# Optimization experiments

Measured on AMD Instinct MI355X. Metric: run time of the kernel, lower is better.

Reference implementation:

```python
"""Two consecutive layers of a conditioned hybrid decoder trunk with parallel head groups (Hymba-style).

Each layer: adaLN-modulated pre-RMSNorm -> ONE combined input projection whose columns are split among
four token-mixer head groups (short gated conv, stick-breaking attention, MoBA block-sparse attention with
QK-norm + rotary, Conformer convolution module) -> concatenation -> ONE output projection -> gated residual;
then adaLN-modulated pre-RMSNorm -> squared-ReLU MLP -> gated residual. All mixers are causal.

Inputs:
  x          (BATCH, SEQ, D_MODEL) float32   residual stream
  c          (BATCH, D_MODEL)      float32   per-sequence conditioning vector
  positions  (BATCH, SEQ)          int32     absolute positions (rotary)
  per-layer parameters stacked on a leading DEPTH axis
Output:
  (BATCH, SEQ, D_MODEL)
"""
import math
import jax, jax.numpy as jnp
from jax import lax

D_MODEL = 1024
BATCH = 8
SEQ = 8192
DEPTH = 2

N_MIXERS = 4
GROUP_WIDTH = D_MODEL // N_MIXERS
MIX_WIDTH = N_MIXERS * GROUP_WIDTH
HEAD_DIM = 64
N_HEADS = GROUP_WIDTH // HEAD_DIM
IN_WIDTH = 11 * GROUP_WIDTH
SHORT_CONV_WIDTH = 3
CONFORMER_CONV_WIDTH = 31
SB_Q_BLOCK = 128
MOBA_BLOCK = 256
MOBA_TOPK = 3
MOBA_Q_CHUNK = 64
ROPE_THETA = 10000.0
D_FF = 4 * D_MODEL
EPS = 1e-6


def rms_norm(x, g):
    xf = x.astype(jnp.float32)
    y = xf * lax.rsqrt(jnp.mean(xf * xf, axis=-1, keepdims=True) + EPS)
    return (y * g.astype(jnp.float32)).astype(x.dtype)


def layer_norm(x, g, b):
    xf = x.astype(jnp.float32)
    mu = jnp.mean(xf, axis=-1, keepdims=True)
    var = jnp.mean(jnp.square(xf - mu), axis=-1, keepdims=True)
    y = (xf - mu) * lax.rsqrt(var + EPS)
    return (y * g.astype(jnp.float32) + b.astype(jnp.float32)).astype(x.dtype)


def causal_depthwise_conv(x, w):
    k = w.shape[0]
    ch = x.shape[-1]
    return lax.conv_general_dilated(
        x, w.astype(x.dtype)[:, None, :], window_strides=(1,), padding=[(k - 1, 0)],
        dimension_numbers=('NWC', 'WIO', 'NWC'), feature_group_count=ch)


def to_heads(t):
    b, s, _ = t.shape
    return t.reshape(b, s, N_HEADS, HEAD_DIM).transpose(0, 2, 1, 3)


def from_heads(t):
    b, h, s, d = t.shape
    return t.transpose(0, 2, 1, 3).reshape(b, s, h * d)


def apply_rope(t, positions):
    half = HEAD_DIM // 2
    inv_freq = jnp.exp(-math.log(ROPE_THETA) * jnp.arange(half, dtype=jnp.float32) / half)
    ang = positions.astype(jnp.float32)[:, None, :, None] * inv_freq
    cos, sin = jnp.cos(ang), jnp.sin(ang)
    tf = t.astype(jnp.float32)
    t1, t2 = tf[..., :half], tf[..., half:]
    return jnp.concatenate([t1 * cos - t2 * sin, t2 * cos + t1 * sin], axis=-1).astype(t.dtype)


def stick_breaking_attention(q, k, v):
    b, h, s, d = q.shape
    nq = s // SB_Q_BLOCK
    scale = 1.0 / math.sqrt(d)
    q_blocks = q.reshape(b, h, nq, SB_Q_BLOCK, d).transpose(2, 0, 1, 3, 4)
    starts = jnp.arange(nq, dtype=jnp.int32) * SB_Q_BLOCK
    kf = k.astype(jnp.float32)
    vf = v.astype(jnp.float32)
    kpos = jnp.arange(s, dtype=jnp.int32)

    def block(args):
        qi, start = args
        z = jnp.einsum('bhqd,bhkd->bhqk', qi.astype(jnp.float32), kf) * scale
        qpos = start + jnp.arange(SB_Q_BLOCK, dtype=jnp.int32)
        mask = kpos[None, :] < qpos[:, None]
        log_1mb = jnp.where(mask, jax.nn.log_sigmoid(-z), 0.0)
        suffix = lax.cumsum(log_1mb, axis=3, reverse=True) - log_1mb
        a = jnp.where(mask, jnp.exp(jax.nn.log_sigmoid(z) + suffix), 0.0)
        return jnp.einsum('bhqk,bhkd->bhqd', a, vf)

    out = lax.map(block, (q_blocks, starts))
    return out.transpose(1, 2, 0, 3, 4).reshape(b, h, s, d).astype(q.dtype)


def moba_attention(q, k, v):
    b, h, s, d = q.shape
    nb = -(-s // MOBA_BLOCK)
    pad = nb * MOBA_BLOCK - s
    kp = jnp.pad(k, ((0, 0), (0, 0), (0, pad), (0, 0)))
    vp = jnp.pad(v, ((0, 0), (0, 0), (0, pad), (0, 0)))
    k_blocks = kp.reshape(b, h, nb, MOBA_BLOCK, d)
    v_blocks = vp.reshape(b, h, nb, MOBA_BLOCK, d)
    k_mean = jnp.mean(k_blocks.astype(jnp.float32), axis=3)
    topk = min(MOBA_TOPK, nb)
    scale = 1.0 / math.sqrt(d)
    nq = s // MOBA_Q_CHUNK
    q_chunks = q.reshape(b, h, nq, MOBA_Q_CHUNK, d).transpose(2, 0, 1, 3, 4)
    starts = jnp.arange(nq, dtype=jnp.int32) * MOBA_Q_CHUNK
    bidx = jnp.arange(b)[:, None, None, None]
    hidx = jnp.arange(h)[None, :, None, None]
    block_ids = jnp.arange(nb, dtype=jnp.int32)

    def chunk(args):
        qi, start = args
        qf = qi.astype(jnp.float32)
        own = start // MOBA_BLOCK
        gate = jnp.einsum('bhqd,bhnd->bhqn', qf, k_mean)
        gate = jnp.where(block_ids < own, gate, -jnp.inf)
        _, idx = lax.top_k(gate, topk)
        sel_valid = jnp.arange(topk, dtype=jnp.int32) < own
        kg = k_blocks[bidx, hidx, idx].astype(jnp.float32)
        vg = v_blocks[bidx, hidx, idx].astype(jnp.float32)
        s_sel = jnp.einsum('bhqd,bhqnkd->bhqnk', qf, kg) * scale
        s_sel = jnp.where(sel_valid[:, None], s_sel, -jnp.inf)
        s_sel = s_sel.reshape(b, h, MOBA_Q_CHUNK, topk * MOBA_BLOCK)
        k_own = lax.dynamic_slice_in_dim(kp, own * MOBA_BLOCK, MOBA_BLOCK, axis=2).astype(jnp.float32)
        v_own = lax.dynamic_slice_in_dim(vp, own * MOBA_BLOCK, MOBA_BLOCK, axis=2).astype(jnp.float32)
        s_own = jnp.einsum('bhqd,bhkd->bhqk', qf, k_own) * scale
        qpos = start + jnp.arange(MOBA_Q_CHUNK, dtype=jnp.int32)
        kpos = own * MOBA_BLOCK + jnp.arange(MOBA_BLOCK, dtype=jnp.int32)
        s_own = jnp.where(kpos[None, :] <= qpos[:, None], s_own, -jnp.inf)
        p = jax.nn.softmax(jnp.concatenate([s_sel, s_own], axis=-1), axis=-1)
        p_sel, p_own = p[..., :topk * MOBA_BLOCK], p[..., topk * MOBA_BLOCK:]
        vg = vg.reshape(b, h, MOBA_Q_CHUNK, topk * MOBA_BLOCK, d)
        return (jnp.einsum('bhqm,bhqmd->bhqd', p_sel, vg)
                + jnp.einsum('bhqk,bhkd->bhqd', p_own, v_own))

    out = lax.map(chunk, (q_chunks, starts))
    return out.transpose(1, 2, 0, 3, 4).reshape(b, h, s, d).astype(q.dtype)


def qk_norm(t, g):
    return rms_norm(t, g)


def hybrid_layer(x, c_act, positions, w_ada, b_ada, g_norm1, w_in, w_sconv, w_cconv, b_cconv,
                 g_cln, b_cln, g_q, g_k, w_out, g_norm2, w_mlp1, w_mlp2):
    G = GROUP_WIDTH
    mod = (c_act @ w_ada + b_ada)[:, None, :]
    shift1, scale1, gate1, shift2, scale2, gate2 = jnp.split(mod, 6, axis=-1)

    hcur = rms_norm(x, g_norm1) * (1.0 + scale1) + shift1
    proj = hcur @ w_in
    sc_b, sc_c, sc_h = proj[..., 0:G], proj[..., G:2 * G], proj[..., 2 * G:3 * G]
    sb_q, sb_k, sb_v = proj[..., 3 * G:4 * G], proj[..., 4 * G:5 * G], proj[..., 5 * G:6 * G]
    mb_q, mb_k, mb_v = proj[..., 6 * G:7 * G], proj[..., 7 * G:8 * G], proj[..., 8 * G:9 * G]
    cf_a, cf_g = proj[..., 9 * G:10 * G], proj[..., 10 * G:11 * G]

    y_a = sc_b * causal_depthwise_conv(sc_c * sc_h, w_sconv)
    y_b = from_heads(stick_breaking_attention(to_heads(sb_q), to_heads(sb_k), to_heads(sb_v)))
    q = apply_rope(qk_norm(to_heads(mb_q), g_q), positions)
    k = apply_rope(qk_norm(to_heads(mb_k), g_k), positions)
    y_c = from_heads(moba_attention(q, k, to_heads(mb_v)))
    u = cf_a * jax.nn.sigmoid(cf_g)
    u = causal_depthwise_conv(u, w_cconv) + b_cconv
    y_d = jax.nn.silu(layer_norm(u, g_cln, b_cln))

    mix = jnp.concatenate([y_a, y_b, y_c, y_d], axis=-1) @ w_out
    x = x + gate1 * mix

    h2 = rms_norm(x, g_norm2) * (1.0 + scale2) + shift2
    f = jnp.square(jax.nn.relu(h2 @ w_mlp1)) @ w_mlp2
    return x + gate2 * f


def setup_inputs(seed: int = 0) -> dict:
    key = jax.random.key(seed)
    ks = jax.random.split(key, 18)
    nrm = jax.random.normal
    f32 = jnp.float32
    G = GROUP_WIDTH
    x = nrm(ks[0], (BATCH, SEQ, D_MODEL), f32)
    c = nrm(ks[1], (BATCH, D_MODEL), f32)
    offsets = jax.random.randint(ks[2], (BATCH, 1), 0, 4096, dtype=jnp.int32)
    positions = (offsets + jnp.arange(SEQ, dtype=jnp.int32)[None, :]).astype(jnp.int32)
    w_ada = nrm(ks[3], (DEPTH, D_MODEL, 6 * D_MODEL), f32) * (0.5 * D_MODEL ** -0.5)
    b_ada = 0.02 * nrm(ks[4], (DEPTH, 6 * D_MODEL), f32)
    g_norm1 = 1.0 + 0.05 * nrm(ks[5], (DEPTH, D_MODEL), f32)
    w_in = nrm(ks[6], (DEPTH, D_MODEL, IN_WIDTH), f32) * D_MODEL ** -0.5
    w_sconv = nrm(ks[7], (DEPTH, SHORT_CONV_WIDTH, G), f32) * SHORT_CONV_WIDTH ** -0.5
    w_cconv = nrm(ks[8], (DEPTH, CONFORMER_CONV_WIDTH, G), f32) * CONFORMER_CONV_WIDTH ** -0.5
    b_cconv = 0.02 * nrm(ks[9], (DEPTH, G), f32)
    g_cln = 1.0 + 0.05 * nrm(ks[10], (DEPTH, G), f32)
    b_cln = 0.02 * nrm(ks[11], (DEPTH, G), f32)
    g_q = 1.0 + 0.05 * nrm(ks[12], (DEPTH, HEAD_DIM), f32)
    g_k = 1.0 + 0.05 * nrm(ks[13], (DEPTH, HEAD_DIM), f32)
    w_out = nrm(ks[14], (DEPTH, MIX_WIDTH, D_MODEL), f32) * MIX_WIDTH ** -0.5
    g_norm2 = 1.0 + 0.05 * nrm(ks[15], (DEPTH, D_MODEL), f32)
    w_mlp1 = nrm(ks[16], (DEPTH, D_MODEL, D_FF), f32) * D_MODEL ** -0.5
    w_mlp2 = nrm(ks[17], (DEPTH, D_FF, D_MODEL), f32) * D_FF ** -0.5
    return {'x': x, 'c': c, 'positions': positions, 'w_ada': w_ada, 'b_ada': b_ada,
            'g_norm1': g_norm1, 'w_in': w_in, 'w_sconv': w_sconv, 'w_cconv': w_cconv,
            'b_cconv': b_cconv, 'g_cln': g_cln, 'b_cln': b_cln, 'g_q': g_q, 'g_k': g_k,
            'w_out': w_out, 'g_norm2': g_norm2, 'w_mlp1': w_mlp1, 'w_mlp2': w_mlp2}


def reference(x, c, positions, w_ada, b_ada, g_norm1, w_in, w_sconv, w_cconv, b_cconv,
              g_cln, b_cln, g_q, g_k, w_out, g_norm2, w_mlp1, w_mlp2):
    c_act = jax.nn.silu(c)
    for l in range(DEPTH):
        x = hybrid_layer(x, c_act, positions, w_ada[l], b_ada[l], g_norm1[l], w_in[l],
                         w_sconv[l], w_cconv[l], b_cconv[l], g_cln[l], b_cln[l],
                         g_q[l], g_k[l], w_out[l], g_norm2[l], w_mlp1[l], w_mlp2[l])
    return x
```

## Files before the change

kernel.hip:

```cpp
#include <hip/hip_runtime.h>
#include <hip/hip_cooperative_groups.h>
#include <cstdio>
#include <cstdint>
namespace cg = cooperative_groups;
namespace pg8 {
#define PG8_LAS __attribute__((address_space(3)))
typedef unsigned short bf16_t;
typedef short bf16x8 __attribute__((ext_vector_type(8)));
typedef float f32x4 __attribute__((ext_vector_type(4)));
typedef unsigned u32x4 __attribute__((ext_vector_type(4)));
constexpr int BM = 256, BK = 64, HALF = 128, HTB = HALF * BK * 2  , STAGE_BYTES = 8 * HTB, NXCD = 8, WGM = 8;

__host__ __device__ __forceinline__ int lds_byte(int r, int c) { const int st = (r >> 4) * 2 + (c >> 5), rr = r & 15, cc = c & 31, ob = rr * 64 + cc * 2; return st * 1024 + (ob ^ (((ob >> 9) & 1) << 5)); }
__host__ __device__ __forceinline__ void stage_rc(int b, int& R, int& C) { const int st = b / 1024, sb = b % 1024, swz = sb ^ (((sb >> 9) & 1) << 5); R = (st >> 1) * 16 + swz / 64; C = (st & 1) * 32 + (swz % 64) / 2; }
__host__ __device__ __forceinline__ int perm32(int rho) { const int n = rho >> 4, i = rho & 15; return 8 * (i >> 2) + 4 * n + (i & 3); }

struct Unit { int pm, pn; };
struct Gemm { const bf16_t* A; const bf16_t* Bt; int M, N, K; };

struct StaticOrder {
    int nM, nN, nwg, G, c;
    __host__ __device__ void init(int M, int N, int G_, int c_) { nM = M / BM; nN = N / BM; nwg = nM * nN; G = G_; c = c_; }
    __host__ __device__ bool next(int i, Unit& u) const {
        const long L = (long)i * G + c; if (L >= nwg) return false;
// ... 122 lines not shown
    if constexpr (SP2) {
        PG8_STAGE(PG8_SB(0, 0), cB, voffB); PG8_STAGE(PG8_SB(0, 1), cB + hstep, voffB); PG8_STAGE(PG8_SA(0, 0), cA, voffA); PG8_STAGE(PG8_SA(0, 1), cA + hstep, voffA);
        if (wr == 1) PG8_BAR;
        PG8_WAIT_V(2); PG8_BAR;
        PG8_STAGE(PG8_SB(1, 0), cB + kstep, voffB); PG8_STAGE(PG8_SA(1, 0), cA + kstep, voffA); PG8_STAGE(PG8_SB(1, 1), cB + hstep + kstep, voffB);
        PG8_WAIT_V(6); PG8_BAR;
    } else {
        PG8_STAGE(PG8_SB(0, 0), cB, voffB); PG8_STAGE(PG8_SA(0, 0), cA, voffA); PG8_STAGE(PG8_SB(0, 1), cB + hstep, voffB); PG8_STAGE(PG8_SA(0, 1), cA + hstep, voffA);
        if (wr == 1) PG8_BAR;
        PG8_WAIT_V(4); PG8_BAR;
        PG8_STAGE(PG8_SB(1, 0), cB + kstep, voffB); PG8_STAGE(PG8_SA(1, 0), cA + kstep, voffA); PG8_STAGE(PG8_SB(1, 1), cB + hstep + kstep, voffB);
        PG8_WAIT_V(6); PG8_BAR;
    }
    for (;;) {
        const bool has_next = S.next(ui + 1, nxt);
        const char* nA = has_next ? (const char*)g.A + (size_t)nxt.pm * tstep : cA; const char* nB = has_next ? (const char*)g.Bt + (size_t)nxt.pn * tstep : cB;
        for (int t = 0; t < nt; t += 2) {
            const bool last = (t == nt - 2);
            const char* a1 = cA + (size_t)(t + 1) * kstep;
            const char* a2 = last ? nA : cA + (size_t)(t + 2) * kstep; const char* b2 = last ? nB : cB + (size_t)(t + 2) * kstep;
            const char* a3 = a2 + kstep; const char* b3 = b2 + kstep;
            if (last && has_next) S.a_ready(nxt);
            if constexpr (SP2) {
            PG8_LDB(B0, 0, 0); PG8_LDB(B1, 0, 1); PG8_SCHED; PG8_LDA(At, 0, 0); PG8_STAGE(PG8_SA(1, 1), a1 + hstep, voffA);
            PG8_WAIT_V(8); PG8_WAIT_L(0); PG8_BAR; PG8_MMA(0, 0, At, B0); PG8_MMA(0, 1, At, B1); PG8_BAR; PG8_SCHED;
            PG8_LDA(At, 0, 1); PG8_STAGE(PG8_SB(0, 0), b2, voffB); PG8_STAGE(PG8_SB(0, 1), b2 + hstep, voffB); PG8_STAGE(PG8_SA(0, 0), a2, voffA);
            PG8_WAIT_V(8); PG8_WAIT_L(0); PG8_BAR; PG8_MMA(1, 0, At, B0); PG8_MMA(1, 1, At, B1); PG8_BAR; PG8_SCHED;
            PG8_LDB(B0, 1, 0); PG8_LDB(B1, 1, 1); PG8_SCHED; PG8_LDA(At, 1, 0); PG8_STAGE(PG8_SA(0, 1), a2 + hstep, voffA);
            PG8_WAIT_V(8); PG8_WAIT_L(0); PG8_BAR; PG8_MMA(0, 0, At, B0); PG8_MMA(0, 1, At, B1); PG8_BAR; PG8_SCHED;
            PG8_LDA(At, 1, 1); PG8_STAGE(PG8_SB(1, 0), b3, voffB); PG8_STAGE(PG8_SB(1, 1), b3 + hstep, voffB); PG8_STAGE(PG8_SA(1, 0), a3, voffA);
            PG8_WAIT_V(8); PG8_WAIT_L(0); PG8_BAR; PG8_MMA(1, 0, At, B0); PG8_MMA(1, 1, At, B1); PG8_BAR; PG8_SCHED;
            } else {
            PG8_LDB(B0, 0, 0); PG8_SCHED; PG8_LDA(At, 0, 0); PG8_STAGE(PG8_SA(1, 1), a1 + hstep, voffA);
            PG8_WAIT_L(8); PG8_BAR; PG8_WAIT_L(0); PG8_MMA(0, 0, At, B0); PG8_BAR; PG8_SCHED;
            PG8_LDB(B1, 0, 1); PG8_STAGE(PG8_SB(0, 0), b2, voffB);
            PG8_BAR; PG8_WAIT_L(0); PG8_MMA(0, 1, At, B1); PG8_BAR;
            PG8_LDA(At, 0, 1); PG8_STAGE(PG8_SA(0, 0), a2, voffA);
            PG8_BAR; PG8_WAIT_L(0); PG8_MMA(1, 0, At, B0); PG8_BAR; PG8_SCHED;
            PG8_STAGE(PG8_SB(0, 1), b2 + hstep, voffB);
            PG8_WAIT_V(6); PG8_BAR; PG8_MMA(1, 1, At, B1); PG8_BAR;
            PG8_LDB(B0, 1, 0); PG8_SCHED; PG8_LDA(At, 1, 0); PG8_STAGE(PG8_SA(0, 1), a2 + hstep, voffA);
            PG8_WAIT_L(8); PG8_BAR; PG8_WAIT_L(0); PG8_MMA(0, 0, At, B0); PG8_BAR; PG8_SCHED;
            PG8_LDB(B1, 1, 1); PG8_STAGE(PG8_SB(1, 0), b3, voffB);
            PG8_BAR; PG8_WAIT_L(0); PG8_MMA(0, 1, At, B1); PG8_BAR;
            PG8_LDA(At, 1, 1); PG8_STAGE(PG8_SA(1, 0), a3, voffA);
            PG8_BAR; PG8_WAIT_L(0); PG8_MMA(1, 0, At, B0); PG8_BAR; PG8_SCHED;
            PG8_STAGE(PG8_SB(1, 1), b3 + hstep, voffB);
            PG8_WAIT_V(6); PG8_BAR; PG8_MMA(1, 1, At, B1); PG8_BAR;
            }
        }
        if constexpr (ALIGN_EPI) { if (wr == 0) PG8_BAR; }
        if constexpr (!Epi::AFTER_DRAIN) { E(acc, cur, wr, wc, fr, fq); S.done(cur); }
        if (!has_next) break;
#pragma unroll
        for (int a = 0; a < 2; ++a)
#pragma unroll
            for (int b = 0; b < 2; ++b)
#pragma unroll
                for (int m = 0; m < 4; ++m)
#pragma unroll
                    for (int n = 0; n < 2; ++n) acc[a][b][m][n] = (f32x4){0.f, 0.f, 0.f, 0.f};
        cur = nxt; cA = nA; cB = nB; ++ui;
        if constexpr (ALIGN_EPI) { if (wr == 1) PG8_BAR; }
    }
    PG8_WAIT_V(0);
    if constexpr (!ALIGN_EPI) { if (wr == 0) PG8_BAR; }
    PG8_BAR;
    if constexpr (Epi::AFTER_DRAIN) { E.fused(acc, cur, wr, wc, fr, fq, lds, wid, lane); S.done(cur); }
#undef PG8_SA
#undef PG8_SB
#undef PG8_STAGE
#undef PG8_LDA
#undef PG8_LDB
#undef PG8_MMA
#undef PG8_WAIT_V
#undef PG8_WAIT_L
#undef PG8_BAR
#undef PG8_SCHED
}
}

constexpr int NB = 8, SEQ = 8192, DM = 1024, MTOK = NB * SEQ, INW = 2816, FF = 4096, NWAVES = 8;
constexpr size_t MiB = 1u << 20;
constexpr size_t WS_MOD = 0, WS_KMEAN = 512 * 1024;
constexpr size_t WS_WIN = 2 * MiB, WS_WOUT = 14 * MiB, WS_W1 = 18 * MiB, WS_W2 = 34 * MiB;
constexpr size_t WS_VTSB = 50 * MiB, WS_VTMB = 82 * MiB;
constexpr size_t WS_XN = 128 * MiB, WS_Y = 256 * MiB, WS_PROJ = 384 * MiB;
constexpr size_t WS_POUT = WS_XN;
constexpr size_t WS_PML = 896 * MiB, WS_QM = 904 * MiB, WS_SQ = 906 * MiB, WS_END = 908 * MiB;
constexpr int LDS_BYTES = 135168;
constexpr int N_PHASES = 21;

typedef unsigned short bf16;
typedef short bf16x8 __attribute__((ext_vector_type(8)));
typedef float f32x4 __attribute__((ext_vector_type(4)));
typedef float f32x2 __attribute__((ext_vector_type(2)));
typedef float f32x16 __attribute__((ext_vector_type(16)));
typedef unsigned u32x4 __attribute__((ext_vector_type(4)));
typedef unsigned u32x2 __attribute__((ext_vector_type(2)));
typedef __bf16 bf16x2_t __attribute__((ext_vector_type(2)));
#define LAS __attribute__((address_space(3)))
__device__ __forceinline__ unsigned pk2(float lo, float hi) { f32x2 v = {lo, hi}; bf16x2_t b = __builtin_convertvector(v, bf16x2_t); return __builtin_bit_cast(unsigned, b); }
__device__ __forceinline__ float bflo(unsigned w) { return __uint_as_float(w << 16); }
__device__ __forceinline__ float bfhi(unsigned w) { return __uint_as_float(w & 0xffff0000u); }
__device__ __forceinline__ void unpack8(const u32x4 w, float (&f)[8]) {
    f[0] = bflo(w.x); f[1] = bfhi(w.x); f[2] = bflo(w.y); f[3] = bfhi(w.y); f[4] = bflo(w.z); f[5] = bfhi(w.z); f[6] = bflo(w.w); f[7] = bfhi(w.w); }
__device__ __forceinline__ u32x4 pack8(const float (&f)[8]) { u32x4 w; w.x = pk2(f[0], f[1]); w.y = pk2(f[2], f[3]); w.z = pk2(f[4], f[5]); w.w = pk2(f[6], f[7]); return w; }
__device__ __forceinline__ float wave_sum(float v) {
#pragma unroll
    for (int o = 1; o < 64; o <<= 1) v += __shfl_xor(v, o);
    return v;
}
__device__ __forceinline__ float ex2(float x) { return __builtin_amdgcn_exp2f(x); }
__device__ __forceinline__ float lg2(float x) { return __builtin_amdgcn_logf(x); }

struct Args { const float* in[18]; float* out; unsigned char* ws; int ph_lo, ph_hi; };

__device__ __forceinline__ void p0_transpose_item(const float* W, int K, int N, bf16* WT, LAS float* scr, int item, int lane) {
    const int nblk = N / 32, kb = item / nblk, nb = item % nblk, k0 = 64 * kb, n0 = 32 * nb;
#pragma unroll 8
    for (int i = 0; i < 32; ++i) { const int kk = 2 * i + (lane >> 5); scr[kk * 33 + (lane & 31)] = W[(size_t)(k0 + kk) * N + n0 + (lane & 31)]; }
    asm volatile("s_waitcnt lgkmcnt(0)" ::: "memory");
    const int c = lane & 7;
#pragma unroll
    for (int j = 0; j < 4; ++j) { const int n = (lane >> 3) + 8 * j; const LAS float* s = scr + (8 * c) * 33 + n;
        u32x4 o; o.x = pk2(s[0 * 33], s[1 * 33]); o.y = pk2(s[2 * 33], s[3 * 33]); o.z = pk2(s[4 * 33], s[5 * 33]); o.w = pk2(s[6 * 33], s[7 * 33]);
        *(u32x4*)(WT + (size_t)(n0 + n) * K + k0 + 8 * c) = o; }
    asm volatile("s_waitcnt lgkmcnt(0)" ::: "memory");
}

__device__ __forceinline__ void p0_prologue(const Args& a, unsigned char* lds, int tid, int lane, int wave, int bx, int G) {
    {
        float* cact = (float*)lds;
        float* red = (float*)(lds + 32768);
        const float* c = a.in[1]; const float* w_ada = a.in[3]; const float* b_ada = a.in[4];
        float* mod = (float*)(a.ws + WS_MOD);
        if (bx < 192) { for (int i = tid; i < 8192; i += 512) { const float v = c[i]; cact[i] = v / (1.f + __expf(-v)); } }
        __syncthreads();
        for (int it = bx; it < 192; it += G) {
            const int l = it / 96, cgp = it % 96;
            const float* W = w_ada + (size_t)l * 1024 * 6144 + cgp * 64 + lane;
            float acc[8];
#pragma unroll
            for (int b = 0; b < 8; ++b) acc[b] = 0.f;
            for (int k = wave * 128; k < wave * 128 + 128; k += 4) {
                const float w0 = W[(size_t)k * 6144], w1 = W[(size_t)(k + 1) * 6144], w2 = W[(size_t)(k + 2) * 6144], w3 = W[(size_t)(k + 3) * 6144];
#pragma unroll
                for (int b = 0; b < 8; ++b) { const f32x4 cv = *(const f32x4*)(cact + b * 1024 + k); acc[b] += cv.x * w0 + cv.y * w1 + cv.z * w2 + cv.w * w3; }
            }
#pragma unroll
            for (int b = 0; b < 8; ++b) red[(wave * 8 + b) * 64 + lane] = acc[b];
            __syncthreads();
            { const int b = tid >> 6, j = tid & 63; float s = 0.f;
#pragma unroll
              for (int w = 0; w < 8; ++w) s += red[(w * 8 + b) * 64 + j];
              mod[(size_t)(l * 8 + b) * 6144 + cgp * 64 + j] = s + b_ada[l * 6144 + cgp * 64 + j]; }
            __syncthreads();
        }
        __syncthreads();
    }
    {
        LAS float* scr = (LAS float*)((LAS unsigned char*)lds + wave * 16384);
        const int gw = bx * NWAVES + wave, NGW = G * NWAVES;
        constexpr int I_IN = (DM / 64) * (INW / 32), I_OUT = (DM / 64) * (DM / 32), I_1 = (DM / 64) * (FF / 32), I_2 = (FF / 64) * (DM / 32);
        constexpr int PER_L = I_IN + I_OUT + I_1 + I_2;
        for (int it = gw; it < 2 * PER_L; it += NGW) {
// ... 236 lines not shown
    for (int kk = 0; kk < 4; ++kk) s = MFMA32(kf[kk], qf[kk], s);
    if (MODE == 2) {
#pragma unroll
        for (int r = 0; r < 16; ++r) if (kidx(r, hi) > ql) s[r] = NEG;
    }
    float tm = s[0];
#pragma unroll
    for (int r = 1; r < 16; ++r) tm = fmaxf(tm, s[r]);
    tm = fmaxf(tm, __shfl_xor(tm, 32));
    tm = sel ? tm : NEG;
    if (__any(tm > mref + 16.f)) { const float mn = fmaxf(mref, tm), al = ex2(mref - mn); lsum *= al; o[0] *= al; o[1] *= al; mref = mn; }
    const float me = sel ? mref : INFINITY;
    float p[16];
#pragma unroll
    for (int r = 0; r < 16; ++r) { p[r] = ex2(s[r] - me); lsum += p[r]; }
    pv_acc(o, vf, p);
}
__device__ __forceinline__ unsigned topk_mask(const float* km, const bf16x8 (&qf)[4], int own, int lane) {
    const int hi = lane >> 5;
    f32x16 g = {};
#pragma unroll
    for (int kk = 0; kk < 4; ++kk) { const float* kp = km + (lane & 31) * 64 + 16 * kk + 8 * hi; const f32x4 x0 = *(const f32x4*)kp, x1 = *(const f32x4*)(kp + 4);
        u32x4 wh; wh.x = pk2(x0.x, x0.y); wh.y = pk2(x0.z, x0.w); wh.z = pk2(x1.x, x1.y); wh.w = pk2(x1.z, x1.w);
        u32x4 wl; wl.x = pk2(x0.x - bflo(wh.x), x0.y - bfhi(wh.x)); wl.y = pk2(x0.z - bflo(wh.y), x0.w - bfhi(wh.y)); wl.z = pk2(x1.x - bflo(wh.z), x1.y - bfhi(wh.z)); wl.w = pk2(x1.z - bflo(wh.w), x1.w - bfhi(wh.w));
        g = MFMA32(__builtin_bit_cast(bf16x8, wh), qf[kk], g); g = MFMA32(__builtin_bit_cast(bf16x8, wl), qf[kk], g); }
    float gv[16];
#pragma unroll
    for (int r = 0; r < 16; ++r) gv[r] = (crow(r, hi) < own) ? g[r] : NEG;
    unsigned mask = 0u;
#pragma unroll
    for (int round = 0; round < 3; ++round) {
        float bm = gv[0]; int bi = crow(0, hi);
#pragma unroll
        for (int r = 1; r < 16; ++r) if (gv[r] > bm) { bm = gv[r]; bi = crow(r, hi); }
        const float pm = __shfl_xor(bm, 32); const int pi = __shfl_xor(bi, 32);
        const bool takep = (pm > bm) || (pm == bm && pi < bi);
        const float cm = takep ? pm : bm; const int ci = takep ? pi : bi;
        if (cm > -1e29f) mask |= 1u << ci;
#pragma unroll
        for (int r = 0; r < 16; ++r) if (crow(r, hi) == ci) gv[r] = NEG;
    }
    return mask;
}
__device__ __forceinline__ void moba_select(const bf16* proj, const float* kmean, unsigned* QM, unsigned long long* SQ, int bh, int chunk, int lane) {
    const int b = bh >> 2, h = bh & 3, qstart = chunk * 64, own = chunk >> 2;
    const bf16* Qb = proj + (size_t)b * SEQ * INW + 1536 + h * 64;
    unsigned m0 = 0u, m1 = 0u;
    if (own > 0) { bf16x8 q0[4], q1[4]; load_q(q0, Qb + (size_t)qstart * INW, lane); load_q(q1, Qb + (size_t)(qstart + 32) * INW, lane);
        m0 = topk_mask(kmean + (size_t)bh * 32 * 64, q0, own, lane); m1 = topk_mask(kmean + (size_t)bh * 32 * 64, q1, own, lane); }
    if (lane < 32) { QM[(size_t)bh * SEQ + qstart + lane] = m0; QM[(size_t)bh * SEQ + qstart + 32 + lane] = m1; }
    unsigned long long mine = 0ull;
#pragma unroll
    for (int n = 0; n < 32; ++n) { const unsigned long long b0 = __ballot((m0 >> n) & 1u) & 0xffffffffull, b1 = __ballot((m1 >> n) & 1u) & 0xffffffffull; const unsigned long long v = b0 | (b1 << 32); if (lane == n) mine = v; }
    if (lane < 32) SQ[((size_t)bh * 128 + chunk) * 32 + lane] = mine;
}
__device__ __forceinline__ int select_nth(unsigned long long m, int r) {
    int pos = 0; unsigned w = (unsigned)m; int c = __popc(w);
    if (r >= c) { r -= c; w = (unsigned)(m >> 32); pos = 32; }
    c = __popc(w & 0xffffu); if (r >= c) { r -= c; w >>= 16; pos += 16; }
    c = __popc(w & 0xffu); if (r >= c) { r -= c; w >>= 8; pos += 8; }
    c = __popc(w & 0xfu); if (r >= c) { r -= c; w >>= 4; pos += 4; }
    c = __popc(w & 3u); if (r >= c) { r -= c; w >>= 2; pos += 2; }
    if (r >= (int)(w & 1u)) pos += 1;
    return pos;
}
__device__ __forceinline__ void moba_past(const bf16* proj, const bf16* vt, const unsigned* QM, const unsigned long long* SQ, bf16* POUT, f32x2* PML, int bh, int w, int lane) {
    const int b = bh >> 2, h = bh & 3, hi = lane >> 5, ql = lane & 31;
    const bf16* Qb = proj + (size_t)b * SEQ * INW + 1536 + h * 64;
    const bf16* Kb = proj + (size_t)b * SEQ * INW + 1792 + h * 64;
    const bf16* VTb = vt + (size_t)bh * 64 * SEQ;
    const unsigned long long* sq = SQ + (size_t)bh * 128 * 32;
    int gbase = 0;
    for (int n = 0; n < 31; ++n) {
        const int c0 = 2 * lane;
        const unsigned long long m0 = (c0 >= 4 * (n + 1)) ? sq[c0 * 32 + n] : 0ull;
        const unsigned long long m1 = (c0 + 1 >= 4 * (n + 1)) ? sq[(c0 + 1) * 32 + n] : 0ull;
        const int cA = __popcll(m0), tot = cA + __popcll(m1);
        int incl = tot;
#pragma unroll
        for (int o = 1; o < 64; o <<= 1) { const int t = __shfl_up(incl, o); if (lane >= o) incl += t; }
        const int ex = incl - tot, T = __builtin_amdgcn_readlane(incl, 63);
        const int ntile = (T + 31) >> 5;
        for (int k = (w - gbase) & 63; k < ntile; k += 64) {
            const int p = 32 * k + ql;
            unsigned long long cand = __ballot(tot > 0 && ex < 32 * k + 32 && ex + tot > 32 * k);
            int qidx = (n + 1) * 256;
            while (cand) {
                const int j = __ffsll((long long)cand) - 1; cand &= cand - 1ull;
                const int exj = __builtin_amdgcn_readlane(ex, j), totj = __builtin_amdgcn_readlane(tot, j), cAj = __builtin_amdgcn_readlane(cA, j);
                const unsigned m0lo = __builtin_amdgcn_readlane((unsigned)m0, j), m0hi = __builtin_amdgcn_readlane((unsigned)(m0 >> 32), j);
                const unsigned m1lo = __builtin_amdgcn_readlane((unsigned)m1, j), m1hi = __builtin_amdgcn_readlane((unsigned)(m1 >> 32), j);
                if (p >= exj && p < exj + totj) { int r = p - exj; unsigned long long mm = ((unsigned long long)m0hi << 32) | m0lo; int ch = 2 * j;
                    if (r >= cAj) { r -= cAj; mm = ((unsigned long long)m1hi << 32) | m1lo; ch += 1; }
                    qidx = ch * 64 + select_nth(mm, r); }
            }
            const bool valid = p < T;
            bf16x8 q[4];
            { const bf16* qp = Qb + (size_t)qidx * INW + 8 * hi;
#pragma unroll
              for (int kk = 0; kk < 4; ++kk) q[kk] = *(const bf16x8*)(qp + 16 * kk); }
            f32x16 o[2] = {}; float mref = NEG, lsum = 0.f;
            bf16x8 kf[4], vf[4];
            for (int t = 0; t < 8; ++t) { load_k(kf, Kb, n * 256 + 32 * t, lane); load_v(vf, VTb, n * 256 + 32 * t, lane); mb_qt<1>(kf, vf, q, o, mref, lsum, true, ql, hi); }
            lsum += __shfl_xor(lsum, 32);
            if (valid) { const unsigned qm = QM[(size_t)bh * SEQ + qidx]; const int slot = __popc(qm & ((1u << n) - 1u));
                const size_t pi = ((size_t)bh * SEQ + qidx) * 3 + slot;
                store_o_p(POUT + pi * 64 + 4 * hi, o, 1.f / lsum);
                if (hi == 0) PML[pi] = (f32x2){mref, lsum}; }
        }
        gbase += ntile;
    }
}
__device__ __forceinline__ void moba_own(const bf16* proj, const bf16* vt, const bf16* POUT, const f32x2* PML, bf16* Y, int bh, int qt, int lane) {
    const int b = bh >> 2, h = bh & 3, hi = lane >> 5, ql = lane & 31, q0r = qt * 32, own = qt >> 3;
    const bf16* Qb = proj + (size_t)b * SEQ * INW + 1536 + h * 64;
    const bf16* Kb = proj + (size_t)b * SEQ * INW + 1792 + h * 64;
    const bf16* VTb = vt + (size_t)bh * 64 * SEQ;
    bf16x8 q[4]; load_q(q, Qb + (size_t)q0r * INW, lane);
    f32x16 o[2] = {}; float mref = NEG, lsum = 0.f;
    bf16x8 kf[4], vf[4];
    load_k(kf, Kb, q0r, lane); load_v(vf, VTb, q0r, lane);
    mb_qt<2>(kf, vf, q, o, mref, lsum, true, ql, hi);
    for (int key0 = own * 256; key0 < q0r; key0 += 32) { load_k(kf, Kb, key0, lane); load_v(vf, VTb, key0, lane); mb_qt<1>(kf, vf, q, o, mref, lsum, true, ql, hi); }
    lsum += __shfl_xor(lsum, 32);
    const int ns = own < 3 ? own : 3;
    const size_t pi = ((size_t)bh * SEQ + q0r + ql) * 3;
    f32x2 ml[3]; float M = mref;
#pragma unroll
    for (int s = 0; s < 3; ++s) { ml[s] = (f32x2){NEG, 0.f}; if (s < ns) { ml[s] = PML[pi + s]; M = fmaxf(M, ml[s].x); } }
    const float wown = ex2(mref - M); float den = lsum * wown;
    o[0] *= wown; o[1] *= wown;
#pragma unroll
    for (int s = 0; s < 3; ++s) if (s < ns) { const float wsl = ml[s].y * ex2(ml[s].x - M); den += wsl; const bf16* ps = POUT + (pi + s) * 64 + 4 * hi;
#pragma unroll
        for (int dh = 0; dh < 2; ++dh)
#pragma unroll
            for (int g4 = 0; g4 < 4; ++g4) { const u32x2 v = *(const u32x2*)(ps + dh * 32 + 8 * g4);
                o[dh][4 * g4] += wsl * bflo(v.x); o[dh][4 * g4 + 1] += wsl * bfhi(v.x); o[dh][4 * g4 + 2] += wsl * bflo(v.y); o[dh][4 * g4 + 3] += wsl * bfhi(v.y); } }
    store_o(Y + (size_t)(b * SEQ + q0r) * DM + 512 + h * 64, o, 1.f / den, lane);
}

#ifndef MK_PER_PHASE
#define MK_PER_PHASE 0
#endif
__global__ void __launch_bounds__(NWAVES * 64, 2) hybrid_fwd(Args a) {
    extern __shared__ __attribute__((aligned(16))) unsigned char lds[];
    cg::grid_group grid = cg::this_grid();
    const int G = gridDim.x, bx = blockIdx.x;
    const int wave0 = __builtin_amdgcn_readfirstlane((int)threadIdx.x >> 6);
#define PHASE_IDS int lane = (int)__builtin_amdgcn_mbcnt_hi(~0u, __builtin_amdgcn_mbcnt_lo(~0u, 0u)); asm volatile("" : "+v"(lane)); const int wave = wave0; const int tid = wave * 64 + lane; const int gw = bx * NWAVES + wave; (void)tid; (void)gw;
    const int vcu = (G % 8 == 0) ? (bx % 8) * (G / 8) + bx / 8 : bx;
    const int NGW = G * NWAVES;
    unsigned char* ws = a.ws;
    float* mod = (float*)(ws + WS_MOD);
    float* kmean = (float*)(ws + WS_KMEAN);
    bf16* XN = (bf16*)(ws + WS_XN); bf16* Yb = (bf16*)(ws + WS_Y); bf16* PROJ = (bf16*)(ws + WS_PROJ); bf16* HB = (bf16*)(ws + WS_PROJ);
    bf16* VTSB = (bf16*)(ws + WS_VTSB); bf16* VTMB = (bf16*)(ws + WS_VTMB);
    bf16* POUT = (bf16*)(ws + WS_POUT); f32x2* PML = (f32x2*)(ws + WS_PML); unsigned* QM = (unsigned*)(ws + WS_QM); unsigned long long* SQ = (unsigned long long*)(ws + WS_SQ);
    const int lo = a.ph_lo, hi_ = a.ph_hi; (void)lo; (void)hi_;
#if MK_PER_PHASE
#define IN(k) (lo <= (k) && (k) < hi_)
#define SEAM(k) do { if (IN(k) && IN((k) + 1)) grid.sync(); } while (0)
#else
#define IN(k) true
#define SEAM(k) grid.sync()
#endif

#ifndef NO_P0
    if (IN(0)) { PHASE_IDS p0_prologue(a, lds, tid, lane, wave, bx, G); }
#endif
    SEAM(0);
    for (int l = 0; l < 2; ++l) {
        const int pb = 1 + 10 * l;
        const float* mod_l = mod + (size_t)l * 8 * 6144;
        const float* xin = (l == 0) ? a.in[0] : a.out;
        if (IN(pb + 0)) { PHASE_IDS norm_phase(xin, XN, a.in[5] + l * DM, mod_l, 0, gw, NGW, lane); }
        SEAM(pb + 0);
        if (IN(pb + 1)) { PHASE_IDS
            pg8::Gemm g{XN, (const bf16*)(ws + WS_WIN) + (size_t)l * INW * DM, MTOK, INW, DM}; pg8::StaticOrder S; S.init(MTOK, INW, G, bx);
            pg8::EpiProj E{PROJ, INW, VTSB, VTMB};
#ifndef NO_G1
            pg8::gemm_phase<pg8::EpiProj, pg8::StaticOrder, true, true>((PG8_LAS unsigned char*)lds, g, S, E, tid);
#endif
        }
        SEAM(pb + 1);
        if (IN(pb + 2)) { PHASE_IDS
#ifndef NO_PREP
            for (int it = bx; it < 256; it += G) prep_item(PROJ, (const int*)a.in[2], a.in[12] + l * 64, a.in[13] + l * 64, kmean, lds, it, tid);
#endif
#ifndef NO_CF
            for (int it = bx; it < MTOK / 32; it += G) cf_item(PROJ, Yb, a.in[8] + l * 31 * 256, a.in[9] + l * 256, a.in[10] + l * 256, a.in[11] + l * 256, lds, it, tid, lane, wave);
#endif
#ifndef NO_SC
            for (int it = bx; it < MTOK / 64; it += G) sc_item(PROJ, Yb, a.in[7] + l * 3 * 256, it, tid);
#endif
#ifndef NO_SB
            for (int it = vcu * NWAVES + wave; it < 32 * 256; it += NGW) sb_item(PROJ, VTSB, Yb, it >> 8, it & 255, lane);
#endif
        }
        SEAM(pb + 2);
        if (IN(pb + 3)) { PHASE_IDS
#ifndef NO_MOBA
            for (int it = vcu * NWAVES + wave; it < 32 * 128; it += NGW) moba_select(PROJ, kmean, QM, SQ, it >> 7, it & 127, lane);
#endif
        }
        SEAM(pb + 3);
        if (IN(pb + 4)) { PHASE_IDS
#ifndef NO_MOBA
            for (int wi = vcu * NWAVES + wave; wi < 32 * 64; wi += NGW) moba_past(PROJ, VTMB, QM, SQ, POUT, PML, wi >> 6, wi & 63, lane);
#endif
        }
        SEAM(pb + 4);
        if (IN(pb + 5)) { PHASE_IDS
#ifndef NO_MOBA
            for (int it = vcu * NWAVES + wave; it < 32 * 256; it += NGW) moba_own(PROJ, VTMB, POUT, PML, Yb, it >> 8, it & 255, lane);
#endif
        }
        SEAM(pb + 5);
        if (IN(pb + 6)) { PHASE_IDS
            pg8::Gemm g{Yb, (const bf16*)(ws + WS_WOUT) + (size_t)l * DM * DM, MTOK, DM, DM}; pg8::StaticOrder S; S.init(MTOK, DM, G, bx);
            pg8::EpiRes E{xin, a.out, mod_l + 2 * 1024};
#ifndef NO_G2
            pg8::gemm_phase<pg8::EpiRes, pg8::StaticOrder, true, true>((PG8_LAS unsigned char*)lds, g, S, E, tid);
#endif
        }
        SEAM(pb + 6);
        if (IN(pb + 7)) { PHASE_IDS norm_phase(a.out, XN, a.in[15] + l * DM, mod_l, 3, gw, NGW, lane); }
        SEAM(pb + 7);
        if (IN(pb + 8)) { PHASE_IDS
            pg8::Gemm g{XN, (const bf16*)(ws + WS_W1) + (size_t)l * FF * DM, MTOK, FF, DM}; pg8::StaticOrder S; S.init(MTOK, FF, G, bx);
            pg8::EpiRelu2 E{HB, FF};
#ifndef NO_G3
            pg8::gemm_phase<pg8::EpiRelu2, pg8::StaticOrder, true, true>((PG8_LAS unsigned char*)lds, g, S, E, tid);
#endif
        }
        SEAM(pb + 8);
        if (IN(pb + 9)) { PHASE_IDS
            pg8::Gemm g{HB, (const bf16*)(ws + WS_W2) + (size_t)l * DM * FF, MTOK, DM, FF}; pg8::StaticOrder S; S.init(MTOK, DM, G, bx);
            pg8::EpiRes E{a.out, a.out, mod_l + 5 * 1024};
#ifndef NO_G4
            pg8::gemm_phase<pg8::EpiRes, pg8::StaticOrder, true, true>((PG8_LAS unsigned char*)lds, g, S, E, tid);
#endif
        }
        SEAM(pb + 9);
    }
#undef IN
#undef SEAM
}

extern "C" void kernel_launch(void* const* d_in, const int* in_sizes, int n_in, void* d_out, int out_size, void* d_ws, size_t ws_size, hipStream_t stream) {
    static int grid = 0;
    if (grid == 0) {
        if (n_in != 18 || out_size != MTOK * DM || ws_size < WS_END) { fprintf(stderr, "kernel_launch: unexpected shapes (n_in %d out %d ws %zu)\n", n_in, out_size, ws_size); grid = -1; return; }
        int dev = 0, cus = 0, per_cu = 0;
        hipGetDevice(&dev); hipDeviceGetAttribute(&cus, hipDeviceAttributeMultiprocessorCount, dev);
        if (hipFuncSetAttribute((const void*)hybrid_fwd, hipFuncAttributeMaxDynamicSharedMemorySize, LDS_BYTES) != hipSuccess) { fprintf(stderr, "kernel_launch: hipFuncSetAttribute failed\n"); grid = -1; return; }
        if (hipOccupancyMaxActiveBlocksPerMultiprocessor(&per_cu, (const void*)hybrid_fwd, NWAVES * 64, LDS_BYTES) != hipSuccess || per_cu < 1) { fprintf(stderr, "kernel_launch: occupancy query says %d\n", per_cu); per_cu = 1; }
        (void)hipGetLastError();
        grid = cus * per_cu;
    }
    if (grid < 0) return;
    Args a{};
    for (int i = 0; i < 18; ++i) a.in[i] = (const float*)d_in[i];
    a.out = (float*)d_out; a.ws = (unsigned char*)d_ws;
#if MK_PER_PHASE
    for (int p = 0; p < N_PHASES; ++p) { a.ph_lo = p; a.ph_hi = p + 1; void* args[] = {&a};
        hipError_t e = hipLaunchCooperativeKernel((const void*)hybrid_fwd, dim3(grid), dim3(NWAVES * 64), args, LDS_BYTES, stream);
        if (e != hipSuccess) { fprintf(stderr, "cooperative launch failed (phase %d): %s (grid %d)\n", p, hipGetErrorString(e), grid); break; } }
#else
    a.ph_lo = 0; a.ph_hi = N_PHASES; void* args[] = {&a};
    hipError_t e = hipLaunchCooperativeKernel((const void*)hybrid_fwd, dim3(grid), dim3(NWAVES * 64), args, LDS_BYTES, stream);
    if (e != hipSuccess) fprintf(stderr, "cooperative launch failed: %s (grid %d)\n", hipGetErrorString(e), grid);
#endif
}
```

Measured before the change: 5.132 ms.

## Replace grid.sync with hierarchical per-XCD barrier and double-buffer MoBA K/V loads

Swaps the cooperative-groups grid barrier between phases for a custom two-level barrier. Blocks first arrive on a per-XCD counter, then one leader per XCD meets at a top-level counter, using agent-scope atomics, sleeps and a spin timeout. A memset before each launch zeroes the control words. Separately, the MoBA past-block loop now prefetches the next K/V tile while computing the current one, hiding load latency at the cost of extra registers.

```diff
diff --git a/kernel.hip b/kernel.hip
--- a/kernel.hip
+++ b/kernel.hip
@@ -228,6 +228,7 @@
 
 constexpr int NB = 8, SEQ = 8192, DM = 1024, MTOK = NB * SEQ, INW = 2816, FF = 4096, NWAVES = 8;
 constexpr size_t MiB = 1u << 20;
+constexpr size_t WS_CTL = 1 * MiB, CTL_ZERO_BYTES = 16384;
 constexpr size_t WS_MOD = 0, WS_KMEAN = 512 * 1024;
 constexpr size_t WS_WIN = 2 * MiB, WS_WOUT = 14 * MiB, WS_W1 = 18 * MiB, WS_W2 = 34 * MiB;
 constexpr size_t WS_VTSB = 50 * MiB, WS_VTMB = 82 * MiB;
@@ -630,6 +631,8 @@
         const int ex = incl - tot, T = __builtin_amdgcn_readlane(incl, 63);
         const int ntile = (T + 31) >> 5;
         for (int k = (w - gbase) & 63; k < ntile; k += 64) {
+            bf16x8 kf[4], vf[4], kg[4], vg[4];
+            load_k(kf, Kb, n * 256, lane); load_v(vf, VTb, n * 256, lane);
             const int p = 32 * k + ql;
             unsigned long long cand = __ballot(tot > 0 && ex < 32 * k + 32 && ex + tot > 32 * k);
             int qidx = (n + 1) * 256;
@@ -648,8 +651,12 @@
 #pragma unroll
               for (int kk = 0; kk < 4; ++kk) q[kk] = *(const bf16x8*)(qp + 16 * kk); }
             f32x16 o[2] = {}; float mref = NEG, lsum = 0.f;
-            bf16x8 kf[4], vf[4];
-            for (int t = 0; t < 8; ++t) { load_k(kf, Kb, n * 256 + 32 * t, lane); load_v(vf, VTb, n * 256 + 32 * t, lane); mb_qt<1>(kf, vf, q, o, mref, lsum, true, ql, hi); }
+            for (int t = 0; t < 8; t += 2) {
+                load_k(kg, Kb, n * 256 + 32 * (t + 1), lane); load_v(vg, VTb, n * 256 + 32 * (t + 1), lane);
+                mb_qt<1>(kf, vf, q, o, mref, lsum, true, ql, hi);
+                if (t + 2 < 8) { load_k(kf, Kb, n * 256 + 32 * (t + 2), lane); load_v(vf, VTb, n * 256 + 32 * (t + 2), lane); }
+                mb_qt<1>(kg, vg, q, o, mref, lsum, true, ql, hi);
+            }
             lsum += __shfl_xor(lsum, 32);
             if (valid) { const unsigned qm = QM[(size_t)bh * SEQ + qidx]; const int slot = __popc(qm & ((1u << n) - 1u));
                 const size_t pi = ((size_t)bh * SEQ + qidx) * 3 + slot;
@@ -688,17 +695,87 @@
     store_o(Y + (size_t)(b * SEQ + q0r) * DM + 512 + h * 64, o, 1.f / den, lane);
 }
 
+#define XB_TMO      128
+#define XB_XCNT(j)  (256  + 64 * (j))
+#define XB_XSUB(j)  (1280 + 64 * (j))
+#define XB_XGEN(j)  (2304 + 64 * (j))
+#define XB_TOP      3328
+#define XB_TOPGEN   3392
+#define XCD_BAR_WORDS 3456
+#define XB_SPIN_CAP (1u << 18)
+
+__device__ __forceinline__ unsigned xb_ld(unsigned* p)              { return __hip_atomic_load(p, __ATOMIC_RELAXED, __HIP_MEMORY_SCOPE_AGENT); }
+__device__ __forceinline__ unsigned xb_add(unsigned* p, unsigned v) { return __hip_atomic_fetch_add(p, v, __ATOMIC_RELAXED, __HIP_MEMORY_SCOPE_AGENT); }
+__device__ __forceinline__ unsigned xb_xcc_id() { return (unsigned)__builtin_amdgcn_s_getreg((3 << 11) | 20) & 0xFu; }
+#define XB_SPIN(cond, bar) do { unsigned _sp = 0; while (cond) { __builtin_amdgcn_s_sleep(1); \
+    if ((++_sp & 255u) == 0u) { if (xb_ld(&(bar)[XB_TMO])) break; if (_sp > XB_SPIN_CAP) { atomicAdd(&(bar)[XB_TMO], 1u); break; } } } } while (0)
+
+struct XcdBarrier {
+    unsigned* bar; unsigned x;
+    volatile LAS unsigned* st;
+};
+
+__device__ __forceinline__ XcdBarrier xcd_barrier_post(unsigned* bar, volatile LAS unsigned* st, bool t0) {
+    XcdBarrier b; b.bar = bar; b.x = xb_xcc_id(); b.st = st;
+    if (t0) (void)xb_add(&bar[XB_XCNT(b.x)], 1u);
+    return b;
+}
+__device__ __forceinline__ void xcd_barrier_complete(unsigned* bar, unsigned x, unsigned& nloc, unsigned& nx) {
+    const unsigned G = gridDim.x * gridDim.y * gridDim.z;
+    unsigned sum, cnt, mine, sp = 0u;
+    for (;;) {
+        sum = 0u; cnt = 0u; mine = 0u;
+#pragma unroll
+        for (unsigned j = 0; j < 16; ++j) { const unsigned c = xb_ld(&bar[XB_XCNT(j)]); sum += c; cnt += (c > 0u) ? 1u : 0u; mine = (j == x) ? c : mine; }
+        if (sum == G) break;
+        __builtin_amdgcn_s_sleep(1);
+        if ((++sp & 255u) == 0u) { if (xb_ld(&bar[XB_TMO])) break; if (sp > XB_SPIN_CAP) { atomicAdd(&bar[XB_TMO], 1u); break; } }
+    }
+    nloc = mine > 0u ? mine : 1u; nx = cnt > 0u ? cnt : 1u;
+}
+
+__device__ __forceinline__ void xcd_barrier(const XcdBarrier& b, bool t0) {
+    asm volatile("s_waitcnt vmcnt(0)" ::: "memory");
+    __syncthreads();
+    if (t0) {
+        unsigned* bar = b.bar;
+        __builtin_amdgcn_s_waitcnt(0);
+        unsigned nloc = b.st[0], nx = b.st[1];
+        if (nloc == 0u) { xcd_barrier_complete(bar, b.x, nloc, nx); b.st[0] = nloc; b.st[1] = nx; }
+        const unsigned old = xb_add(&bar[XB_XSUB(b.x)], 1u);
+        const unsigned gen = old / nloc;
+        if (old + 1u == (gen + 1u) * nloc) {
+            __builtin_amdgcn_fence(__ATOMIC_RELEASE, "agent");
+            asm volatile("s_waitcnt vmcnt(0)" ::: "memory");
+            const unsigned og = xb_add(&bar[XB_TOP], 1u);
+            const unsigned tg = og / nx;
+            if (og + 1u == (tg + 1u) * nx) xb_add(&bar[XB_TOPGEN], 1u);
+            else XB_SPIN(xb_ld(&bar[XB_TOPGEN]) == tg, bar);
+            __builtin_amdgcn_fence(__ATOMIC_ACQUIRE, "agent");
+            xb_add(&bar[XB_XGEN(b.x)], 1u);
+            asm volatile("s_waitcnt vmcnt(0)" ::: "memory");
+        } else {
+            XB_SPIN(xb_ld(&bar[XB_XGEN(b.x)]) == gen, bar);
+            __builtin_amdgcn_fence(__ATOMIC_ACQUIRE, "agent");
+            asm volatile("s_waitcnt vmcnt(0)" ::: "memory");
+        }
+    }
+    __syncthreads();
+}
 #ifndef MK_PER_PHASE
 #define MK_PER_PHASE 0
 #endif
 __global__ void __launch_bounds__(NWAVES * 64, 2) hybrid_fwd(Args a) {
     extern __shared__ __attribute__((aligned(16))) unsigned char lds[];
     cg::grid_group grid = cg::this_grid();
-    const int G = gridDim.x, bx = blockIdx.x;
+    const int G0 = gridDim.x, bx0 = blockIdx.x;
+    volatile LAS unsigned* MISC = (volatile LAS unsigned*)((LAS unsigned char*)lds + 131072);
+    if (threadIdx.x < 32) MISC[threadIdx.x] = 0u;
+    __syncthreads();
     const int wave0 = __builtin_amdgcn_readfirstlane((int)threadIdx.x >> 6);
-#define PHASE_IDS int lane = (int)__builtin_amdgcn_mbcnt_hi(~0u, __builtin_amdgcn_mbcnt_lo(~0u, 0u)); asm volatile("" : "+v"(lane)); const int wave = wave0; const int tid = wave * 64 + lane; const int gw = bx * NWAVES + wave; (void)tid; (void)gw;
-    const int vcu = (G % 8 == 0) ? (bx % 8) * (G / 8) + bx / 8 : bx;
-    const int NGW = G * NWAVES;
+#define PHASE_IDS int lane = (int)__builtin_amdgcn_mbcnt_hi(~0u, __builtin_amdgcn_mbcnt_lo(~0u, 0u)); asm volatile("" : "+v"(lane)); int bx = bx0, G = G0; asm volatile("" : "+s"(bx), "+s"(G));   \
+    const int wave = wave0; const int tid = wave * 64 + lane; const int gw = bx * NWAVES + wave, NGW = G * NWAVES; const int vcu = (G % 8 == 0) ? (bx % 8) * (G / 8) + bx / 8 : bx; (void)tid; (void)gw; (void)NGW; (void)vcu;
+    XcdBarrier bar = xcd_barrier_post((unsigned*)(a.ws + WS_CTL), MISC + 8, threadIdx.x == 0);
     unsigned char* ws = a.ws;
     float* mod = (float*)(ws + WS_MOD);
     float* kmean = (float*)(ws + WS_KMEAN);
@@ -711,13 +788,13 @@
 #define SEAM(k) do { if (IN(k) && IN((k) + 1)) grid.sync(); } while (0)
 #else
 #define IN(k) true
-#define SEAM(k) grid.sync()
+#define SEAM(k) do { unsigned ln_ = __builtin_amdgcn_mbcnt_hi(~0u, __builtin_amdgcn_mbcnt_lo(~0u, 0u)); asm volatile("" : "+v"(ln_)); const bool t0_ = (wave0 == 0) && (ln_ == 0u); xcd_barrier(bar, t0_); } while (0)
 #endif
 
 #ifndef NO_P0
     if (IN(0)) { PHASE_IDS p0_prologue(a, lds, tid, lane, wave, bx, G); }
 #endif
-    SEAM(0);
+    grid.sync();
     for (int l = 0; l < 2; ++l) {
         const int pb = 1 + 10 * l;
         const float* mod_l = mod + (size_t)l * 8 * 6144;
@@ -808,6 +885,7 @@
         grid = cus * per_cu;
     }
     if (grid < 0) return;
+    if (hipMemsetAsync((char*)d_ws + WS_CTL, 0, CTL_ZERO_BYTES, stream) != hipSuccess) { fprintf(stderr, "kernel_launch: memset failed\n"); return; }
     Args a{};
     for (int i = 0; i < 18; ++i) a.in[i] = (const float*)d_in[i];
     a.out = (float*)d_out; a.ws = (unsigned char*)d_ws;
```

After: 4.864 ms. 5.2% less time.
